# Optimization experiments

Hardware: AMD Instinct MI355X
Metric: run time of the kernel (lower is better)

## Reference

```python
import math
import jax
import jax.numpy as jnp
from jax import lax

D_MODEL = 1024
BATCH = 32
SEQ = 2048
DEPTH = 4

GRID_W = 64
CTX_LEN = 256
N_MIXERS = 4
EPS = 1e-6
ROPE_THETA = 10000.0
Q_BLOCK = 128
NEG_INF = -1e30

MLA_HEADS = 16
MLA_NOPE = 64
MLA_ROPE = 32
MLA_QK = MLA_NOPE + MLA_ROPE
MLA_V = 64
MLA_Q_LORA = 384
MLA_KV_LORA = 256

S5_GROUP = 16
S5_GROUPS = D_MODEL // S5_GROUP
S5_STATE = 64
S5_DT_MIN = 1e-3
S5_DT_MAX = 1e-1

NA_HEADS = 16
NA_HEAD_DIM = D_MODEL // NA_HEADS
NA_WIN_H = 8
NA_WIN_W = 16

GQA_HEADS = 8
GQA_KV_HEADS = 2
GQA_HEAD_DIM = D_MODEL // GQA_HEADS

FFN_HIDDEN = -(-(8 * D_MODEL) // (3 * 256)) * 256


def rmsnorm(x, g):
    xf = x.astype(jnp.float32)
    y = xf * lax.rsqrt(jnp.mean(xf * xf, axis=-1, keepdims=True) + EPS)
    return (y * g.astype(jnp.float32)).astype(x.dtype)


def modulate(x, g, shift, scale):
    return rmsnorm(x, g) * (1 + scale) + shift


def ada_terms(cvec, w, b):
    m = jax.nn.silu(cvec) @ w + b
    return jnp.split(m[..., None, :], 6, axis=-1)


def swiglu(h, w_in, w_out):
    a, b = jnp.split(h @ w_in, 2, axis=-1)
    return (jax.nn.silu(a) * b) @ w_out


def axial_rope_tables(n_tokens, rot_dim):
    t = jnp.arange(n_tokens, dtype=jnp.int32)
    axis_dim = rot_dim // 2
    inv_freq = ROPE_THETA ** (-jnp.arange(0, axis_dim, 2, dtype=jnp.float32) / axis_dim)

    def table(pos):
        ang = pos.astype(jnp.float32)[:, None] * inv_freq[None, :]
        return jnp.cos(ang), jnp.sin(ang)

    return table(t // GRID_W), table(t % GRID_W)


def rotate_pairs(x, cos, sin):
    d2 = x.shape[-1] // 2
    x1, x2 = x[..., :d2], x[..., d2:]
    c, s = cos[:, None, :], sin[:, None, :]
    return jnp.concatenate([x1 * c - x2 * s, x1 * s + x2 * c], axis=-1).astype(x.dtype)


def apply_axial_rope(x, tables):
    (cos_r, sin_r), (cos_c, sin_c) = tables
    half = x.shape[-1] // 2
    return jnp.concatenate([rotate_pairs(x[..., :half], cos_r, sin_r),
                            rotate_pairs(x[..., half:], cos_c, sin_c)], axis=-1)


def ctx_attention(q, k, v):
    B, C, H, dk = q.shape
    Hk = k.shape[2]
    qg = q.reshape(B, C, Hk, H // Hk, dk)
    s = jnp.einsum('bqkgd,bnkd->bkgqn', qg, k).astype(jnp.float32) * (dk ** -0.5)
    p = jax.nn.softmax(s, axis=-1).astype(v.dtype)
    o = jnp.einsum('bkgqn,bnkd->bqkgd', p, v)
    return o.reshape(B, C, H, v.shape[-1])


def latent_attention(q, kc, vc, kl, vl):
    B, S, H, dk = q.shape
    Hk = kl.shape[2]
    G = H // Hk
    dv = vl.shape[-1]
    k = jnp.concatenate([kc, kl], axis=1)
    v = jnp.concatenate([vc, vl], axis=1)
    nb = S // Q_BLOCK
    qb = q.reshape(B, nb, Q_BLOCK, Hk, G, dk).transpose(1, 0, 2, 3, 4, 5)
    scale = dk ** -0.5

    def one_block(qi):
        s = jnp.einsum('bqkgd,bnkd->bkgqn', qi, k).astype(jnp.float32) * scale
        p = jax.nn.softmax(s, axis=-1).astype(v.dtype)
        return jnp.einsum('bkgqn,bnkd->bqkgd', p, v)

    o = lax.map(one_block, qb)
    return o.transpose(1, 0, 2, 3, 4, 5).reshape(B, S, H, dv)


def qk_normed_qkv(h, w_qkv, n_q, n_kv, dh, g_qn, g_kn, tables, need_q):
    B, L, _ = h.shape
    q_cols = n_q * dh
    if need_q:
        z = h @ w_qkv
        q = rmsnorm(z[..., :q_cols].reshape(B, L, n_q, dh), g_qn)
        kv = z[..., q_cols:]
    else:
        q = None
        kv = h @ w_qkv[:, q_cols:]
    k = rmsnorm(kv[..., :n_kv * dh].reshape(B, L, n_kv, dh), g_kn)
    v = kv[..., n_kv * dh:].reshape(B, L, n_kv, dh)
    if tables is not None:
        k = apply_axial_rope(k, tables)
        if need_q:
            q = apply_axial_rope(q, tables)
    return q, k, v


def mla_queries(h, w_in, g_q, w_uq, g_qn, tables):
    B, L, _ = h.shape
    cq = rmsnorm(h @ w_in[:, :MLA_Q_LORA], g_q)
    q = rmsnorm((cq @ w_uq).reshape(B, L, MLA_HEADS, MLA_QK), g_qn)
    if tables is not None:
        q = jnp.concatenate([q[..., :MLA_NOPE], apply_axial_rope(q[..., MLA_NOPE:], tables)], axis=-1)
    return q


def mla_keys_values(h, w_in, g_kv, w_ukv, g_kn, tables):
    B, L, _ = h.shape
    z = h @ w_in[:, MLA_Q_LORA:]
    ckv = rmsnorm(z[..., :MLA_KV_LORA], g_kv)
    k_rope = jnp.broadcast_to(z[..., None, MLA_KV_LORA:], (B, L, MLA_HEADS, MLA_ROPE))
    kv = (ckv @ w_ukv).reshape(B, L, MLA_HEADS, MLA_NOPE + MLA_V)
    k = rmsnorm(jnp.concatenate([kv[..., :MLA_NOPE], k_rope], axis=-1), g_kn)
    if tables is not None:
        k = jnp.concatenate([k[..., :MLA_NOPE], apply_axial_rope(k[..., MLA_NOPE:], tables)], axis=-1)
    return k, kv[..., MLA_NOPE:]


def mla_mixer(hc, hl, w_in, g_q, g_kv, w_uq, w_ukv, g_qn, g_kn, w_o, tables, ctx_out):
    B, S, _ = hl.shape
    kc, vc = mla_keys_values(hc, w_in, g_kv, w_ukv, g_kn, None)
    kl, vl = mla_keys_values(hl, w_in, g_kv, w_ukv, g_kn, tables)
    ql = mla_queries(hl, w_in, g_q, w_uq, g_qn, tables)
    yl = latent_attention(ql, kc, vc, kl, vl).reshape(B, S, MLA_HEADS * MLA_V) @ w_o
    yc = None
    if ctx_out:
        qc = mla_queries(hc, w_in, g_q, w_uq, g_qn, None)
        yc = ctx_attention(qc, kc, vc).reshape(B, hc.shape[1], MLA_HEADS * MLA_V) @ w_o
    return yc, yl


def s5_discretise(a_re, a_im, log_dt, b_re, b_im):
    f32 = jnp.float32
    a_re, a_im = a_re.astype(f32), a_im.astype(f32)
    b_re, b_im = b_re.astype(f32), b_im.astype(f32)
    dt = jnp.exp(log_dt.astype(f32))[:, None]
    mag = jnp.exp(dt * a_re)
    ab_re = mag * jnp.cos(dt * a_im)
    ab_im = mag * jnp.sin(dt * a_im)
    den = a_re * a_re + a_im * a_im
    nr = ab_re - 1.0
    f_re = (nr * a_re + ab_im * a_im) / den
    f_im = (ab_im * a_re - nr * a_im) / den
    bb_re = f_re[..., None] * b_re - f_im[..., None] * b_im
    bb_im = f_re[..., None] * b_im + f_im[..., None] * b_re
    return ab_re, ab_im, bb_re, bb_im


def complex_affine_combine(e1, e2):
    a1r, a1i, b1r, b1i = e1
    a2r, a2i, b2r, b2i = e2
    return (a2r * a1r - a2i * a1i, a2r * a1i + a2i * a1r,
            a2r * b1r - a2i * b1i + b2r, a2r * b1i + a2i * b1r + b2i)


def s5_scan(ab_re, ab_im, bu_re, bu_im, reverse):
    L = bu_re.shape[1]
    a_re = jnp.broadcast_to(ab_re, (1, L) + ab_re.shape)
    a_im = jnp.broadcast_to(ab_im, (1, L) + ab_im.shape)
    _, _, h_re, h_im = lax.associative_scan(complex_affine_combine, (a_re, a_im, bu_re, bu_im),
                                            reverse=reverse, axis=1)
    return h_re, h_im


def s5_drive(u, bb_re, bb_im):
    return (jnp.einsum('blgc,gpc->blgp', u, bb_re), jnp.einsum('blgc,gpc->blgp', u, bb_im))


def s5_readout(h_re, h_im, c_re, c_im):
    return jnp.einsum('blgp,gcp->blgc', h_re, c_re) - jnp.einsum('blgp,gcp->blgc', h_im, c_im)


def s5_glu(y, w_glu):
    g = jax.nn.gelu(y)
    a, b = jnp.split(g @ w_glu, 2, axis=-1)
    return a * jax.nn.sigmoid(b)


def s5_mixer(hc, hl, a_re, a_im, log_dt, b_re, b_im, c_re, c_im, d_skip, w_glu, ctx_out):
    f32 = jnp.float32
    B, S, D = hl.shape
    C = hc.shape[1]
    uc = hc.astype(f32).reshape(B, C, S5_GROUPS, S5_GROUP)
    ul = hl.astype(f32).reshape(B, S, S5_GROUPS, S5_GROUP)
    yl = d_skip.astype(f32) * hl.astype(f32)
    yc = d_skip.astype(f32) * hc.astype(f32) if ctx_out else None
    for direction in range(2):
        reverse = direction == 1
        ab_re, ab_im, bb_re, bb_im = s5_discretise(a_re[direction], a_im[direction], log_dt[direction],
                                                   b_re[direction], b_im[direction])
        cr, ci = c_re[direction].astype(f32), c_im[direction].astype(f32)
        bc_re, bc_im = s5_drive(uc, bb_re, bb_im)
        sc_re, sc_im = s5_scan(ab_re, ab_im, bc_re, bc_im, reverse)
        edge_c = 0 if reverse else C - 1
        h0_re, h0_im = sc_re[:, edge_c], sc_im[:, edge_c]
        bl_re, bl_im = s5_drive(ul, bb_re, bb_im)
        edge_l = S - 1 if reverse else 0
        bl_re = bl_re.at[:, edge_l].add(ab_re * h0_re - ab_im * h0_im)
        bl_im = bl_im.at[:, edge_l].add(ab_re * h0_im + ab_im * h0_re)
        sl_re, sl_im = s5_scan(ab_re, ab_im, bl_re, bl_im, reverse)
        yl = yl + s5_readout(sl_re, sl_im, cr, ci).reshape(B, S, D)
        if ctx_out:
            yc = yc + s5_readout(sc_re, sc_im, cr, ci).reshape(B, C, D)
    out_l = s5_glu(yl.astype(hl.dtype), w_glu)
    out_c = s5_glu(yc.astype(hc.dtype), w_glu) if ctx_out else None
    return out_c, out_l


def na_mixer(hc, hl, w_qkv, g_qn, g_kn, rpb, w_o, ctx_out):
    B, S, _ = hl.shape
    rows = S // GRID_W
    kh = min(NA_WIN_H, rows)
    qc, kc, vc = qk_normed_qkv(hc, w_qkv, NA_HEADS, NA_HEADS, NA_HEAD_DIM, g_qn, g_kn, None, ctx_out)
    ql, kl, vl = qk_normed_qkv(hl, w_qkv, NA_HEADS, NA_HEADS, NA_HEAD_DIM, g_qn, g_kn, None, True)
    grid = (B, rows, GRID_W, NA_HEADS, NA_HEAD_DIM)
    q_grid, k_grid, v_grid = ql.reshape(grid), kl.reshape(grid), vl.reshape(grid)
    j = jnp.arange(GRID_W)
    col_start = jnp.clip(j - NA_WIN_W // 2, 0, GRID_W - NA_WIN_W)
    col_ok = (j[None, :] >= col_start[:, None]) & (j[None, :] < col_start[:, None] + NA_WIN_W)
    col_idx = jnp.clip(j[None, :] - j[:, None] + NA_WIN_W - 1, 0, 2 * NA_WIN_W - 2)
    key_ok = jnp.broadcast_to(col_ok[:, None, :], (GRID_W, kh, GRID_W)).reshape(GRID_W, kh * GRID_W)
# ... rest of the reference not shown
```

## Files before the change

kernel.hip:

```cpp
#include <hip/hip_runtime.h>
#include <hip/hip_cooperative_groups.h>
#include <cstdio>
#include <cstring>
namespace cg = cooperative_groups;

#define DI __device__ __forceinline__
#define LAS __attribute__((address_space(3)))
typedef unsigned short bf16_t;
typedef short bf16x8 __attribute__((ext_vector_type(8)));
typedef short s16x4 __attribute__((ext_vector_type(4)));
typedef float f32x4 __attribute__((ext_vector_type(4)));
typedef float f32x16 __attribute__((ext_vector_type(16)));
typedef unsigned u32x4 __attribute__((ext_vector_type(4)));
typedef unsigned u32x2 __attribute__((ext_vector_type(2)));
typedef __bf16 bf2_t __attribute__((ext_vector_type(2)));
typedef float f2_t __attribute__((ext_vector_type(2)));

constexpr int NB = 32, SEQ = 2048, CTXL = 256, TT = 2304, NR = NB * TT, DM = 1024, FH = 2816;
constexpr float EPS = 1e-6f, LOG2E = 1.4426950408889634f, L2_10000 = 13.287712379549449f;
constexpr int LDS_BYTES = 131072 + 64;

enum { I_X, I_C, I_CTX, I_CCTX, I_ADAW, I_ADAB, I_NMIX, I_NFFN, I_FWIN, I_FWOUT,
       I_MWIN, I_MGQ, I_MGKV, I_MWUQ, I_MWUKV, I_MGQN, I_MGKN, I_MWO,
       I_SARE, I_SAIM, I_SLDT, I_SBRE, I_SBIM, I_SCRE, I_SCIM, I_SD, I_SWGLU,
// ... 342 lines not shown
    const int wave = TIDX >> 6, lane = TIDX & 63;
    for (int row = BIDX * 8 + wave; row < NR; row += gridDim.x * 8) {
        const int b = row / TT, t = row - b * TT;
        if (skipctx && t < CTXL) continue;
        const size_t ro = t < CTXL ? ((size_t)(b * CTXL + t) << 10) : ((size_t)(b * SEQ + t - CTXL) << 10);
        const float* src = (t < CTXL ? ctx_in : lat_in) + ro;
        const float* sh = ada + (size_t)(t < CTXL ? 32 : b) * 6144 + shidx * 1024;
        const float* sc = sh + 1024;
        f32x4 a[4];
        a[0] = *(const f32x4*)(src + lane * 8); a[1] = *(const f32x4*)(src + lane * 8 + 4);
        a[2] = *(const f32x4*)(src + 512 + lane * 8); a[3] = *(const f32x4*)(src + 512 + lane * 8 + 4);
        float ss = 0.f;
#pragma unroll
        for (int i = 0; i < 4; ++i)
#pragma unroll
            for (int j = 0; j < 4; ++j) ss += a[i][j] * a[i][j];
        ss = wsum(ss);
        const float r = rsqrtf(ss * (1.f / 1024.f) + EPS);
        if (copy) {
            float* dst = (t < CTXL ? ctx_out : lat_out) + ro;
            *(f32x4*)(dst + lane * 8) = a[0]; *(f32x4*)(dst + lane * 8 + 4) = a[1];
            *(f32x4*)(dst + 512 + lane * 8) = a[2]; *(f32x4*)(dst + 512 + lane * 8 + 4) = a[3];
        }
#pragma unroll
        for (int hf = 0; hf < 2; ++hf) {
            const int c0 = hf * 512 + lane * 8;
            float y[8];
#pragma unroll
            for (int q = 0; q < 2; ++q) {
                const f32x4 gv = *(const f32x4*)(g + c0 + q * 4), sv = *(const f32x4*)(sc + c0 + q * 4), hv = *(const f32x4*)(sh + c0 + q * 4);
#pragma unroll
                for (int j = 0; j < 4; ++j) y[q * 4 + j] = a[hf * 2 + q][j] * r * gv[j] * (1.f + sv[j]) + hv[j];
            }
            *(u32x4*)(H + ((size_t)row << 10) + c0) = pack8(y);
        }
    }
}

DI void mla_rope8(float* v, int sub, int s) {
    const float pos = (float)((sub < 2) ? (s >> 6) : (s & 63));
    const bool isx2 = sub & 1;
#pragma unroll
    for (int i = 0; i < 8; ++i) {
        const float other = __shfl_xor(v[i], 1);
        const float ang = pos * fexp2(-(float)i * (L2_10000 / 8.f));
        const float c = __cosf(ang), sn = __sinf(ang);
        v[i] = isx2 ? (other * sn + v[i] * c) : (v[i] * c - other * sn);
    }
}

DI void mla_r2(bf16_t* QB, bf16_t* KV, const bf16_t* Z, const float* gqn, const float* gkn) {
    const int TIDX = otid(); const int BIDX = obid(); (void)TIDX; (void)BIDX;
    const int wave = TIDX >> 6, lane = TIDX & 63, hd = lane >> 2, sub = lane & 3;
    for (int row = BIDX * 8 + wave; row < NR; row += gridDim.x * 8) {
        const int b = row / TT, t = row - b * TT; const bool latent = t >= CTXL; const int s = t - CTXL;
        const bf16_t* z = Z + (size_t)row * 768;
        bf16_t* qp = QB + (size_t)row * 1536 + hd * 96;
        bf16_t* kp = KV + (size_t)row * 2560 + hd * 160;
        unsigned zq[3];
#pragma unroll
        for (int i = 0; i < 3; ++i) zq[i] = *(const unsigned*)(z + lane * 6 + 2 * i);
        const u32x2 zk = *(const u32x2*)(z + 384 + lane * 4);
        const u32x4 q0 = *(const u32x4*)(qp + sub * 16), q1 = *(const u32x4*)(qp + sub * 16 + 8), q2 = *(const u32x4*)(qp + 64 + sub * 8);
        const u32x4 k0 = *(const u32x4*)(kp + sub * 16), k1 = *(const u32x4*)(kp + sub * 16 + 8);
        const u32x4 v0 = *(const u32x4*)(kp + 64 + sub * 16), v1 = *(const u32x4*)(kp + 64 + sub * 16 + 8);
        const u32x4 k2 = *(const u32x4*)(z + 640 + sub * 8);
        asm volatile("s_waitcnt vmcnt(0)" ::: "memory");
        float sq0 = 0.f, sk0 = 0.f;
#pragma unroll
        for (int i = 0; i < 3; ++i) { const float a0 = bf_lo(zq[i]), a1 = bf_hi(zq[i]); sq0 += a0 * a0 + a1 * a1; }
        { const float a0 = bf_lo(zk[0]), a1 = bf_hi(zk[0]), a2 = bf_lo(zk[1]), a3 = bf_hi(zk[1]); sk0 = a0 * a0 + a1 * a1 + a2 * a2 + a3 * a3; }
        sq0 = wsum(sq0); sk0 = wsum(sk0);
        const float rq0 = rsqrtf(sq0 * (1.f / 384.f) + EPS), rk0 = rsqrtf(sk0 * (1.f / 256.f) + EPS);
        float qn[16], qr[8], kn[16], kr[8], vv[16];
        unpack8(q0, qn); unpack8(q1, qn + 8); unpack8(q2, qr);
        unpack8(k0, kn); unpack8(k1, kn + 8); unpack8(k2, kr);
        unpack8(v0, vv); unpack8(v1, vv + 8);
#pragma unroll
        for (int i = 0; i < 16; ++i) { qn[i] *= rq0; kn[i] *= rk0; vv[i] *= rk0; }
#pragma unroll
        for (int i = 0; i < 8; ++i) qr[i] *= rq0;
        float sq = 0.f, sk = 0.f;
#pragma unroll
        for (int i = 0; i < 16; ++i) { sq += qn[i] * qn[i]; sk += kn[i] * kn[i]; }
#pragma unroll
        for (int i = 0; i < 8; ++i) { sq += qr[i] * qr[i]; sk += kr[i] * kr[i]; }
        sq += __shfl_xor(sq, 1); sq += __shfl_xor(sq, 2);
        sk += __shfl_xor(sk, 1); sk += __shfl_xor(sk, 2);
        const float rq = rsqrtf(sq * (1.f / 96.f) + EPS), rk = rsqrtf(sk * (1.f / 96.f) + EPS);
#pragma unroll
        for (int i = 0; i < 16; ++i) { qn[i] *= rq * gqn[sub * 16 + i]; kn[i] *= rk * gkn[sub * 16 + i]; }
#pragma unroll
        for (int i = 0; i < 8; ++i) { qr[i] *= rq * gqn[64 + sub * 8 + i]; kr[i] *= rk * gkn[64 + sub * 8 + i]; }
        if (latent) { mla_rope8(qr, sub, s); mla_rope8(kr, sub, s); }
        *(u32x4*)(qp + sub * 16) = pack8(qn); *(u32x4*)(qp + sub * 16 + 8) = pack8(qn + 8); *(u32x4*)(qp + 64 + sub * 8) = pack8(qr);
        *(u32x4*)(kp + sub * 16) = pack8(kn); *(u32x4*)(kp + sub * 16 + 8) = pack8(kn + 8); *(u32x4*)(kp + 64 + sub * 8) = pack8(kr);
        *(u32x4*)(kp + 96 + sub * 16) = pack8(vv); *(u32x4*)(kp + 96 + sub * 16 + 8) = pack8(vv + 8);
    }
}

template <int HD, int LPH, int ROPE>
DI void headnorm_phase(bf16_t* X, int stride, int nq, int koff, int nk, const float* gq, const float* gk) {
    const int TIDX = otid(); const int BIDX = obid(); (void)TIDX; (void)BIDX;
    constexpr int HPP = 64 / LPH;
    const int wave = TIDX >> 6, lane = TIDX & 63, sub = lane % LPH, hl = lane / LPH;
    for (int row = BIDX * 8 + wave; row < NR; row += gridDim.x * 8) {
        const int b = row / TT, t = row - b * TT; const bool latent = t >= CTXL; const int s = t - CTXL;
        for (int pass = 0; pass < 2; ++pass) {
            const int nh = pass ? nk : nq, base = pass ? koff : 0; const float* g = pass ? gk : gq;
            for (int h0 = 0; h0 < nh; h0 += HPP) {
                const int hd = h0 + hl; const bool act = hd < nh;
                bf16_t* ptr = X + (size_t)row * stride + base + hd * HD + sub * 16;
                u32x4 u0 = (u32x4){0, 0, 0, 0}, u1 = (u32x4){0, 0, 0, 0};
                if (act) { u0 = *(const u32x4*)ptr; u1 = *(const u32x4*)(ptr + 8); }
                float v[16]; unpack8(u0, v); unpack8(u1, v + 8);
                float ss = 0.f;
#pragma unroll
                for (int i = 0; i < 16; ++i) ss += v[i] * v[i];
#pragma unroll
                for (int o = 1; o < LPH; o <<= 1) ss += __shfl_xor(ss, o);
                const float rr = rsqrtf(ss * (1.f / HD) + EPS);
#pragma unroll
                for (int i = 0; i < 16; ++i) v[i] *= rr * g[sub * 16 + i];
                if (ROPE) {
                    if (latent) {
                        const int axis = sub >> 2; const bool isx2 = (sub >> 1) & 1;
                        const float pos = (float)(axis ? (s & 63) : (s >> 6));
#pragma unroll
                        for (int i = 0; i < 16; ++i) {
                            const float other = __shfl_xor(v[i], 2);
                            const int fi = (sub & 1) * 16 + i;
                            const float ang = pos * fexp2(-(float)fi * (L2_10000 / 32.f));
                            const float c = __cosf(ang), sn = __sinf(ang);
                            v[i] = isx2 ? (other * sn + v[i] * c) : (v[i] * c - other * sn);
                        }
                    }
                }
                if (act) { *(u32x4*)ptr = pack8(v); *(u32x4*)(ptr + 8) = pack8(v + 8); }
            }
        }
    }
}

struct AttnArgs { const bf16_t* Q; const bf16_t* K; const bf16_t* V; bf16_t* O; int qs, qh, ks, kh, vs, vh, nheads, gshift, ctx_out; const float* rpb; float sc; };

template <int DK, int DV, int NA>
DI void attn_phase(LAS unsigned char* lds, const AttnArgs a) {
    const int TIDX = otid(); const int BIDX = obid(); (void)TIDX; (void)BIDX;
    constexpr int KROW = DK * 2 + 16, VROW = DV * 2 + 16;
    constexpr int KBUF = 64 * KROW, VBUF = 64 * VROW;
    constexpr int OFFK = 0, OFFV = 2 * KBUF, OFFR = OFFV + 2 * VBUF;
    constexpr int KCH = DK / 8, VCH = DV / 8, NKC = 64 * KCH, NVC = 64 * VCH;
    constexpr int KPT = (NKC + 511) / 512, VPT = (NVC + 511) / 512;
    const int tid = TIDX, wave = __builtin_amdgcn_readfirstlane(tid >> 6), lane = tid & 63, r = lane & 31, hh = lane >> 5;
    const int i16 = lane & 15, tq = i16 >> 2, tp = i16 & 3, blk = (lane >> 4) & 1;
    const int nlat = NB * a.nheads * 8, ntot = nlat + (a.ctx_out ? NB * a.nheads : 0);
    LAS float* rpbL = (LAS float*)(lds + OFFR);
    for (int item = BIDX; item < ntot; item += gridDim.x) {
        int b, h, qb = 0; const bool isctx = item >= nlat;
        if (!isctx) { qb = item & 7; const int bh = item >> 3; h = bh % a.nheads; b = bh / a.nheads; }
        else { const int bh = item - nlat; h = bh % a.nheads; b = bh / a.nheads; }
        const int hk = h >> a.gshift;
        const size_t rb = (size_t)b * TT;
        const bf16_t* Kb = a.K + hk * a.kh; const bf16_t* Vb = a.V + hk * a.vh;
        int ntiles = isctx ? 4 : 36, rlo = 0, wi = 0, wr0 = 0, c0 = 0;
        if (NA) {
            if (!isctx) { const int i0 = qb * 4; rlo = clampi(i0 - 4, 0, 24); const int rhi = clampi(i0 - 1, 0, 24) + 8; ntiles = 4 + rhi - rlo;
                wi = i0 + (wave >> 1); wr0 = clampi(wi - 4, 0, 24); c0 = (wave & 1) * 32; }
            if (tid < 465) rpbL[tid] = a.rpb[h * 465 + tid] * LOG2E;
        }
        const size_t qrow = rb + (isctx ? 0 : 256 + qb * 256) + wave * 32 + r;
        bf16x8 qf[DK / 16];
#pragma unroll
        for (int k0 = 0; k0 < DK / 16; ++k0) qf[k0] = *(const bf16x8*)(a.Q + qrow * a.qs + h * a.qh + k0 * 16 + hh * 8);
        u32x4 kreg[KPT], vreg[VPT];
#define ATT_TILE_ROW(j) ((NA && (j) >= 4) ? rb + 256 + (size_t)(rlo + (j) - 4) * 64 : rb + (size_t)(j) * 64)
#define ATT_GLOAD(j) do { const size_t _tr = ATT_TILE_ROW(j); \
        _Pragma("unroll") for (int _i = 0; _i < KPT; ++_i) { const int _c = tid + _i * 512; if (_c < NKC) { const int _row = _c / KCH, _cc = _c - _row * KCH; kreg[_i] = *(const u32x4*)(Kb + (_tr + _row) * a.ks + _cc * 8); } } \
        _Pragma("unroll") for (int _i = 0; _i < VPT; ++_i) { const int _c = tid + _i * 512; if (_c < NVC) { const int _row = _c / VCH, _cc = _c - _row * VCH; vreg[_i] = *(const u32x4*)(Vb + (_tr + _row) * a.vs + _cc * 8); } } } while (0)
#define ATT_LSTORE(buf) do { \
        _Pragma("unroll") for (int _i = 0; _i < KPT; ++_i) { const int _c = tid + _i * 512; if (_c < NKC) { const int _row = _c / KCH, _cc = _c - _row * KCH; *(LAS u32x4*)(lds + OFFK + (buf) * KBUF + _row * KROW + _cc * 16) = kreg[_i]; } } \
        _Pragma("unroll") for (int _i = 0; _i < VPT; ++_i) { const int _c = tid + _i * 512; if (_c < NVC) { const int _row = _c / VCH, _cc = _c - _row * VCH; *(LAS u32x4*)(lds + OFFV + (buf) * VBUF + _row * VROW + _cc * 16) = vreg[_i]; } } } while (0)
        ATT_GLOAD(0); ATT_LSTORE(0);
        __syncthreads();
        f32x16 o[DV / 32];
#pragma unroll
        for (int d = 0; d < DV / 32; ++d)
#pragma unroll
            for (int i = 0; i < 16; ++i) o[d][i] = 0.f;
        float m_run = -1e30f, lsum = 0.f;
        for (int j = 0; j < ntiles; ++j) {
            const bool more = j + 1 < ntiles;
            if (more) ATT_GLOAD(j + 1);
            bool active = true; int kr = 0;
            if (NA && j >= 4) { kr = rlo + j - 4; active = (kr >= wr0) && (kr < wr0 + 8); }
            if (active) {
                const LAS unsigned char* Kt = lds + OFFK + (j & 1) * KBUF;
                const LAS unsigned char* Vt = lds + OFFV + (j & 1) * VBUF;
                f32x16 s[2];
#pragma unroll
                for (int kb = 0; kb < 2; ++kb) {
#pragma unroll
                    for (int i = 0; i < 16; ++i) s[kb][i] = 0.f;
#pragma unroll
                    for (int k0 = 0; k0 < DK / 16; ++k0) {
                        const bf16x8 kf = *(const LAS bf16x8*)(Kt + (kb * 32 + r) * KROW + k0 * 32 + hh * 16);
                        s[kb] = __builtin_amdgcn_mfma_f32_32x32x16_bf16(kf, qf[k0], s[kb], 0, 0, 0);
                    }
                }
                float mx = m_run;
                if (NA && j >= 4) {
                    const int ri = kr - wi + 7, qj = c0 + r, cs = clampi(qj - 8, 0, 48);
#pragma unroll
                    for (int kb = 0; kb < 2; ++kb)
#pragma unroll
                        for (int i = 0; i < 16; ++i) {
                            const int kj = kb * 32 + (i & 3) + 8 * (i >> 2) + 4 * hh;
                            const bool valid = (kj >= cs) && (kj < cs + 16);
                            const int ci = clampi(kj - qj + 15, 0, 30);
                            const float bias = rpbL[ri * 31 + ci];
                            const float x = valid ? s[kb][i] * a.sc + bias : -1e30f;
                            s[kb][i] = x; mx = fmaxf(mx, x);
                        }
                } else {
#pragma unroll
                    for (int kb = 0; kb < 2; ++kb)
#pragma unroll
                        for (int i = 0; i < 16; ++i) { const float x = s[kb][i] * a.sc; s[kb][i] = x; mx = fmaxf(mx, x); }
                }
                mx = fmaxf(mx, __shfl_xor(mx, 32));
                const float alpha = fexp2(m_run - mx);
                m_run = mx; lsum *= alpha;
#pragma unroll
                for (int d = 0; d < DV / 32; ++d)
#pragma unroll
                    for (int i = 0; i < 16; ++i) o[d][i] *= alpha;
#pragma unroll
                for (int kb = 0; kb < 2; ++kb)
#pragma unroll
                    for (int i = 0; i < 16; ++i) { const float pp = fexp2(s[kb][i] - mx); lsum += pp; s[kb][i] = pp; }
#pragma unroll
                for (int kb = 0; kb < 2; ++kb)
#pragma unroll
                    for (int st = 0; st < 2; ++st) {
                        const u32x4 pu = (u32x4){pk_bf16(s[kb][8 * st], s[kb][8 * st + 1]), pk_bf16(s[kb][8 * st + 2], s[kb][8 * st + 3]),
                                                 pk_bf16(s[kb][8 * st + 4], s[kb][8 * st + 5]), pk_bf16(s[kb][8 * st + 6], s[kb][8 * st + 7])};
                        const bf16x8 pf = __builtin_bit_cast(bf16x8, pu);
#pragma unroll
                        for (int d = 0; d < DV / 32; ++d) {
                            const LAS unsigned char* ad = Vt + (kb * 32 + 16 * st + 4 * hh + tq) * VROW + (d * 32 + 16 * blk + 4 * tp) * 2;
                            const s16x4 lo = __builtin_amdgcn_ds_read_tr16_b64_v4i16((LAS s16x4*)ad);
                            const s16x4 hi = __builtin_amdgcn_ds_read_tr16_b64_v4i16((LAS s16x4*)(ad + 8 * VROW));
                            const bf16x8 vf = __builtin_shufflevector(lo, hi, 0, 1, 2, 3, 4, 5, 6, 7);
                            o[d] = __builtin_amdgcn_mfma_f32_32x32x16_bf16(vf, pf, o[d], 0, 0, 0);
                        }
                    }
            }
            if (more) ATT_LSTORE((j + 1) & 1);
            __syncthreads();
        }
        lsum += __shfl_xor(lsum, 32);
        const float inv = frcp(lsum);
        bf16_t* orow = a.O + (qrow << 10) + h * DV;
#pragma unroll
        for (int d = 0; d < DV / 32; ++d)
#pragma unroll
            for (int g = 0; g < 4; ++g)
                *(u32x2*)(orow + d * 32 + 8 * g + 4 * hh) = (u32x2){pk_bf16(o[d][4 * g] * inv, o[d][4 * g + 1] * inv), pk_bf16(o[d][4 * g + 2] * inv, o[d][4 * g + 3] * inv)};
#undef ATT_TILE_ROW
#undef ATT_GLOAD
#undef ATT_LSTORE
    }
}

DI void s5_scan_phase(LAS unsigned char* lds, const Params& p, bf16_t* H, float* YF) {
    const int TIDX = otid(); const int BIDX = obid(); (void)TIDX; (void)BIDX;
    const int wave = __builtin_amdgcn_readfirstlane(TIDX >> 6), lane = TIDX & 63;
    LAS float* BU = (LAS float*)(lds + wave * 12800);
    LAS bf16_t* Hh = (LAS bf16_t*)(lds + wave * 12800 + 8448);
    const int l15 = lane & 15, l4 = lane >> 4;
    for (int item = BIDX * 8 + wave; item < NB * 64; item += gridDim.x * 8) {
        const int g = item & 63, b = item >> 6;
        const float dsk = p.in[I_SD][g * 16 + l15];
        for (int dir = 0; dir < 2; ++dir) {
            const int pg = dir * 64 + g;
            const float dt = __expf(p.in[I_SLDT][pg]);
            const float* are = p.in[I_SARE] + pg * 64; const float* aim = p.in[I_SAIM] + pg * 64;
            float abr, abi;
            { const float ar = are[lane], ai = aim[lane]; const float mag = __expf(dt * ar); abr = mag * __cosf(dt * ai); abi = mag * __sinf(dt * ai); }
            bf16x8 bfr[8], cfr[4];
#pragma unroll
            for (int nt = 0; nt < 8; ++nt) {
                const int st = (nt & 3) * 16 + l15;
                const float ar = are[st], ai = aim[st]; const float mag = __expf(dt * ar);
                const float er = mag * __cosf(dt * ai), ei = mag * __sinf(dt * ai);
                const float den = ar * ar + ai * ai, nr = er - 1.f;
                const float fre = (nr * ar + ei * ai) / den, fim = (ei * ar - nr * ai) / den;
                float bb[8];
#pragma unroll
                for (int j = 0; j < 8; ++j) bb[j] = 0.f;
                if (lane < 32) {
                    const float* br = p.in[I_SBRE] + ((size_t)pg * 64 + st) * 16 + l4 * 8; const float* bi = p.in[I_SBIM] + ((size_t)pg * 64 + st) * 16 + l4 * 8;
#pragma unroll
                    for (int j = 0; j < 8; ++j) bb[j] = (nt < 4) ? (fre * br[j] - fim * bi[j]) : (fre * bi[j] + fim * br[j]);
                }
                bfr[nt] = __builtin_bit_cast(bf16x8, pack8(bb));
            }
#pragma unroll
            for (int kk = 0; kk < 4; ++kk) {
                const int k = (kk & 1) * 32 + l4 * 8;
                const float* cp = (kk < 2 ? p.in[I_SCRE] : p.in[I_SCIM]) + ((size_t)pg * 16 + l15) * 64 + k;
                float cc[8];
#pragma unroll
                for (int j = 0; j < 8; ++j) cc[j] = (kk < 2) ? cp[j] : -cp[j];
                cfr[kk] = __builtin_bit_cast(bf16x8, pack8(cc));
            }
            float hr = 0.f, hi = 0.f;
            for (int j = 0; j < 144; ++j) {
                const int tb = dir ? (j < 16 ? 16 * (15 - j) : 256 + 16 * (143 - j)) : 16 * j;
                const size_t row0 = (size_t)b * TT + tb;
                bf16x8 uf = (bf16x8){0, 0, 0, 0, 0, 0, 0, 0};
                if (lane < 32) uf = *(const bf16x8*)(H + ((row0 + l15) << 10) + g * 16 + l4 * 8);
#pragma unroll
                for (int nt = 0; nt < 8; ++nt) {
                    const f32x4 acc = __builtin_amdgcn_mfma_f32_16x16x32_bf16(uf, bfr[nt], (f32x4){0.f, 0.f, 0.f, 0.f}, 0, 0, 0);
#pragma unroll
                    for (int i = 0; i < 4; ++i) BU[(l4 * 4 + i) * 132 + nt * 16 + l15] = acc[i];
                }
                float bur[16], bui[16];
#pragma unroll
                for (int tt = 0; tt < 16; ++tt) { bur[tt] = BU[tt * 132 + lane]; bui[tt] = BU[tt * 132 + 64 + lane]; }
                if (dir) {
#pragma unroll
                    for (int tt = 15; tt >= 0; --tt) {
                        const float nhr = abr * hr - abi * hi + bur[tt], nhi = abr * hi + abi * hr + bui[tt];
                        hr = nhr; hi = nhi;
                        const unsigned pr = pk_bf16(hr, hi);
                        Hh[tt * 136 + lane] = (bf16_t)(pr & 0xffffu); Hh[tt * 136 + 64 + lane] = (bf16_t)(pr >> 16);
                    }
                } else {
#pragma unroll
                    for (int tt = 0; tt < 16; ++tt) {
                        const float nhr = abr * hr - abi * hi + bur[tt], nhi = abr * hi + abi * hr + bui[tt];
                        hr = nhr; hi = nhi;
                        const unsigned pr = pk_bf16(hr, hi);
                        Hh[tt * 136 + lane] = (bf16_t)(pr & 0xffffu); Hh[tt * 136 + 64 + lane] = (bf16_t)(pr >> 16);
                    }
                }
                f32x4 ya = (f32x4){0.f, 0.f, 0.f, 0.f};
#pragma unroll
                for (int kk = 0; kk < 4; ++kk) {
                    const bf16x8 af = *(const LAS bf16x8*)(Hh + l15 * 136 + kk * 32 + l4 * 8);
                    ya = __builtin_amdgcn_mfma_f32_16x16x32_bf16(af, cfr[kk], ya, 0, 0, 0);
                }
                if (dir == 0) {
#pragma unroll
                    for (int i = 0; i < 4; ++i) YF[((row0 + l4 * 4 + i) << 10) + g * 16 + l15] = ya[i];
                } else {
#pragma unroll
                    for (int i = 0; i < 4; ++i) {
                        const size_t o = ((row0 + l4 * 4 + i) << 10) + g * 16 + l15;
                        const float u = __uint_as_float(((unsigned)H[o]) << 16);
                        const float y = gelu_tanh(dsk * u + YF[o] + ya[i]);
                        H[o] = (bf16_t)(pk_bf16(y, 0.f) & 0xffffu);
                    }
                }
            }
        }
    }
}

#define XB_TMO      128
#define XB_XCNT(j)  (256  + 64 * (j))
#define XB_XSUB(j)  (1280 + 64 * (j))
#define XB_XGEN(j)  (2304 + 64 * (j))
#define XB_TOP      3328
#define XB_TOPGEN   3392
#define XCD_BAR_WORDS 3456
#define XB_SPIN_CAP (1u << 18)
DI unsigned xb_ld(unsigned* p)              { return __hip_atomic_load(p, __ATOMIC_RELAXED, __HIP_MEMORY_SCOPE_AGENT); }
DI unsigned xb_add(unsigned* p, unsigned v) { return __hip_atomic_fetch_add(p, v, __ATOMIC_RELAXED, __HIP_MEMORY_SCOPE_AGENT); }
DI unsigned xb_xcc_id() { return (unsigned)__builtin_amdgcn_s_getreg((3 << 11) | 20) & 0xFu; }
#define XB_SPIN(cond, bar) do { unsigned _sp = 0; while (cond) { __builtin_amdgcn_s_sleep(1); \
    if ((++_sp & 255u) == 0u) { if (xb_ld(&(bar)[XB_TMO])) break; if (_sp > XB_SPIN_CAP) { atomicAdd(&(bar)[XB_TMO], 1u); break; } } } } while (0)
struct XcdBarrier { unsigned* bar; unsigned x; volatile LAS unsigned* st; };
DI XcdBarrier xcd_barrier_post(unsigned* bar, volatile LAS unsigned* st) {
    XcdBarrier b; b.bar = bar; b.x = xb_xcc_id(); b.st = st;
    if (threadIdx.x == 0) (void)xb_add(&bar[XB_XCNT(b.x)], 1u);
    return b;
}
DI void xcd_barrier_complete(unsigned* bar, unsigned x, unsigned& nloc, unsigned& nx) {
    const unsigned G = gridDim.x * gridDim.y * gridDim.z;
    unsigned sum, cnt, mine, sp = 0u;
    for (;;) {
        sum = 0u; cnt = 0u; mine = 0u;
#pragma unroll
        for (unsigned j = 0; j < 16; ++j) { const unsigned c = xb_ld(&bar[XB_XCNT(j)]); sum += c; cnt += (c > 0u) ? 1u : 0u; mine = (j == x) ? c : mine; }
        if (sum == G) break;
        __builtin_amdgcn_s_sleep(1);
        if ((++sp & 255u) == 0u) { if (xb_ld(&bar[XB_TMO])) break; if (sp > XB_SPIN_CAP) { atomicAdd(&bar[XB_TMO], 1u); break; } }
    }
    nloc = mine > 0u ? mine : 1u; nx = cnt > 0u ? cnt : 1u;
}
DI void xcd_barrier(const XcdBarrier& b) {
    asm volatile("s_waitcnt vmcnt(0)" ::: "memory");
    __syncthreads();
    if (threadIdx.x == 0) {
        unsigned* bar = b.bar;
        __builtin_amdgcn_s_waitcnt(0);
        unsigned nloc = b.st[0], nx = b.st[1];
        if (nloc == 0u) { xcd_barrier_complete(bar, b.x, nloc, nx); b.st[0] = nloc; b.st[1] = nx; }
        const unsigned old = xb_add(&bar[XB_XSUB(b.x)], 1u);
        const unsigned gen = old / nloc;
        if (old + 1u == (gen + 1u) * nloc) {
            __builtin_amdgcn_fence(__ATOMIC_RELEASE, "agent");
            asm volatile("s_waitcnt vmcnt(0)" ::: "memory");
            const unsigned og = xb_add(&bar[XB_TOP], 1u);
            const unsigned tg = og / nx;
            if (og + 1u == (tg + 1u) * nx) xb_add(&bar[XB_TOPGEN], 1u);
            else XB_SPIN(xb_ld(&bar[XB_TOPGEN]) == tg, bar);
            __builtin_amdgcn_fence(__ATOMIC_ACQUIRE, "agent");
            xb_add(&bar[XB_XGEN(b.x)], 1u);
            asm volatile("s_waitcnt vmcnt(0)" ::: "memory");
        } else {
// ... 140 lines not shown
```

Baseline: 12.73 ms.

## Software-pipeline attention: overlap next-tile QK with current PV, split K/V prefetch

```diff
diff --git a/kernel.hip b/kernel.hip
--- a/kernel.hip
+++ b/kernel.hip
@@ -518,13 +518,14 @@
     constexpr int OFFK = 0, OFFV = 2 * KBUF, OFFR = OFFV + 2 * VBUF;
     constexpr int KCH = DK / 8, VCH = DV / 8, NKC = 64 * KCH, NVC = 64 * VCH;
     constexpr int KPT = (NKC + 511) / 512, VPT = (NVC + 511) / 512;
+    constexpr int NK0 = DK / 16, NQG = NK0 / 2;
     const int tid = TIDX, wave = __builtin_amdgcn_readfirstlane(tid >> 6), lane = tid & 63, r = lane & 31, hh = lane >> 5;
     const int i16 = lane & 15, tq = i16 >> 2, tp = i16 & 3, blk = (lane >> 4) & 1;
     const int nlat = NB * a.nheads * 8, ntot = nlat + (a.ctx_out ? NB * a.nheads : 0);
     LAS float* rpbL = (LAS float*)(lds + OFFR);
     for (int item = BIDX; item < ntot; item += gridDim.x) {
         int b, h, qb = 0; const bool isctx = item >= nlat;
-        if (!isctx) { qb = item & 7; const int bh = item >> 3; h = bh % a.nheads; b = bh / a.nheads; }
+        if (!isctx) { const int R = item >> 8, u = item & 255; const int qp = (R * 8 + (u & 7)) * 4 + (u >> 6); qb = (u >> 3) & 7; h = qp % a.nheads; b = qp / a.nheads; }
         else { const int bh = item - nlat; h = bh % a.nheads; b = bh / a.nheads; }
         const int hk = h >> a.gshift;
         const size_t rb = (size_t)b * TT;
@@ -533,7 +534,7 @@
         if (NA) {
             if (!isctx) { const int i0 = qb * 4; rlo = clampi(i0 - 4, 0, 24); const int rhi = clampi(i0 - 1, 0, 24) + 8; ntiles = 4 + rhi - rlo;
                 wi = i0 + (wave >> 1); wr0 = clampi(wi - 4, 0, 24); c0 = (wave & 1) * 32; }
-            if (tid < 465) rpbL[tid] = a.rpb[h * 465 + tid] * LOG2E;
+            if (tid < 465) rpbL[64 + tid] = a.rpb[h * 465 + tid] * LOG2E;
         }
         const size_t qrow = rb + (isctx ? 0 : 256 + qb * 256) + wave * 32 + r;
         bf16x8 qf[DK / 16];
@@ -541,89 +542,99 @@
         for (int k0 = 0; k0 < DK / 16; ++k0) qf[k0] = *(const bf16x8*)(a.Q + qrow * a.qs + h * a.qh + k0 * 16 + hh * 8);
         u32x4 kreg[KPT], vreg[VPT];
 #define ATT_TILE_ROW(j) ((NA && (j) >= 4) ? rb + 256 + (size_t)(rlo + (j) - 4) * 64 : rb + (size_t)(j) * 64)
-#define ATT_GLOAD(j) do { const size_t _tr = ATT_TILE_ROW(j); \
-        _Pragma("unroll") for (int _i = 0; _i < KPT; ++_i) { const int _c = tid + _i * 512; if (_c < NKC) { const int _row = _c / KCH, _cc = _c - _row * KCH; kreg[_i] = *(const u32x4*)(Kb + (_tr + _row) * a.ks + _cc * 8); } } \
+#define ATT_GLOADK(j) do { const size_t _tr = ATT_TILE_ROW(j); \
+        _Pragma("unroll") for (int _i = 0; _i < KPT; ++_i) { const int _c = tid + _i * 512; if (_c < NKC) { const int _row = _c / KCH, _cc = _c - _row * KCH; kreg[_i] = *(const u32x4*)(Kb + (_tr + _row) * a.ks + _cc * 8); } } } while (0)
+#define ATT_GLOADV(j) do { const size_t _tr = ATT_TILE_ROW(j); \
         _Pragma("unroll") for (int _i = 0; _i < VPT; ++_i) { const int _c = tid + _i * 512; if (_c < NVC) { const int _row = _c / VCH, _cc = _c - _row * VCH; vreg[_i] = *(const u32x4*)(Vb + (_tr + _row) * a.vs + _cc * 8); } } } while (0)
-#define ATT_LSTORE(buf) do { \
-        _Pragma("unroll") for (int _i = 0; _i < KPT; ++_i) { const int _c = tid + _i * 512; if (_c < NKC) { const int _row = _c / KCH, _cc = _c - _row * KCH; *(LAS u32x4*)(lds + OFFK + (buf) * KBUF + _row * KROW + _cc * 16) = kreg[_i]; } } \
+#define ATT_LSTOREK(buf) do { \
+        _Pragma("unroll") for (int _i = 0; _i < KPT; ++_i) { const int _c = tid + _i * 512; if (_c < NKC) { const int _row = _c / KCH, _cc = _c - _row * KCH; *(LAS u32x4*)(lds + OFFK + (buf) * KBUF + _row * KROW + _cc * 16) = kreg[_i]; } } } while (0)
+#define ATT_LSTOREV(buf) do { \
         _Pragma("unroll") for (int _i = 0; _i < VPT; ++_i) { const int _c = tid + _i * 512; if (_c < NVC) { const int _row = _c / VCH, _cc = _c - _row * VCH; *(LAS u32x4*)(lds + OFFV + (buf) * VBUF + _row * VROW + _cc * 16) = vreg[_i]; } } } while (0)
-        ATT_GLOAD(0); ATT_LSTORE(0);
+#define ATT_KFRAG(buf, idx) (*(const LAS bf16x8*)(lds + OFFK + (buf) * KBUF + (((idx) / NK0) * 32 + r) * KROW + ((idx) % NK0) * 32 + hh * 16))
+#define ATT_QK(dst, buf) do { \
+        _Pragma("unroll") for (int _x = 0; _x < 2 * NK0; ++_x) { const bf16x8 kf = ATT_KFRAG(buf, _x); \
+            dst[_x / NK0] = __builtin_amdgcn_mfma_f32_32x32x16_bf16(kf, qf[_x % NK0], (_x % NK0) == 0 ? zero16 : dst[_x / NK0], 0, 0, 0); } } while (0)
+#define ATT_ACTIVE(j) (!(NA && (j) >= 4) || ((rlo + (j) - 4 >= wr0) && (rlo + (j) - 4 < wr0 + 8)))
+#define ATT_TILE(j, S, SN) do { \
+        if ((j) + 2 < ntiles) ATT_GLOADK((j) + 2); \
+        if ((j) + 1 < ntiles) ATT_GLOADV((j) + 1); \
+        if (ATT_ACTIVE(j)) { \
+            const int nb = ((j) + 1) & 1; \
+            const LAS unsigned char* Vt = lds + OFFV + ((j) & 1) * VBUF; \
+            bf16x8 kfr[2][NQG]; \
+            _Pragma("unroll") for (int q = 0; q < NQG; ++q) kfr[0][q] = ATT_KFRAG(nb, q); \
+            float mx = m_run; \
+            if (NA && (j) >= 4) { \
+                const int kr = rlo + (j) - 4; \
+                const int ri = kr - wi + 7, qj = c0 + r, cs = clampi(qj - 8, 0, 48); \
+                const LAS float* bp = rpbL + 64 + ri * 31 + (4 * hh - qj + 15); \
+                const int vb = 4 * hh - cs; \
+                _Pragma("unroll") for (int kb = 0; kb < 2; ++kb) \
+                    _Pragma("unroll") for (int i = 0; i < 16; ++i) { \
+                        const int ci = kb * 32 + (i & 3) + 8 * (i >> 2); \
+                        const bool valid = (unsigned)(vb + ci) < 16u; \
+                        const float x = valid ? __builtin_fmaf(S[kb][i], a.sc, bp[ci]) : -1e30f; \
+                        S[kb][i] = x; mx = fmaxf(mx, x); } \
+                mx = fmaxf(mx, __shfl_xor(mx, 32)); \
+            } else { \
+                float mr = -1e30f; \
+                _Pragma("unroll") for (int kb = 0; kb < 2; ++kb) \
+                    _Pragma("unroll") for (int i = 0; i < 16; ++i) mr = fmaxf(mr, S[kb][i]); \
+                mr = fmaxf(mr, __shfl_xor(mr, 32)); \
+                mx = fmaxf(mx, mr * a.sc); \
+            } \
+            if (__any(mx != m_run)) { \
+                const float alpha = fexp2(m_run - mx); \
+                lsum *= alpha; \
+                _Pragma("unroll") for (int d = 0; d < DV / 32; ++d) \
+                    _Pragma("unroll") for (int i = 0; i < 16; ++i) o[d][i] *= alpha; \
+            } \
+            m_run = mx; \
+            __builtin_amdgcn_sched_barrier(0); \
+            _Pragma("unroll") for (int grp = 0; grp < 4; ++grp) { \
+                const int kb = grp >> 1, st = grp & 1; \
+                if (grp < 3) { _Pragma("unroll") for (int q = 0; q < NQG; ++q) kfr[(grp + 1) & 1][q] = ATT_KFRAG(nb, (grp + 1) * NQG + q); } \
+                bf16x8 vf[DV / 32]; \
+                _Pragma("unroll") for (int d = 0; d < DV / 32; ++d) { \
+                    const LAS unsigned char* ad = Vt + (kb * 32 + 16 * st + 4 * hh + tq) * VROW + (d * 32 + 16 * blk + 4 * tp) * 2; \
+                    const s16x4 lo = __builtin_amdgcn_ds_read_tr16_b64_v4i16((LAS s16x4*)ad); \
+                    const s16x4 hi = __builtin_amdgcn_ds_read_tr16_b64_v4i16((LAS s16x4*)(ad + 8 * VROW)); \
+                    vf[d] = __builtin_shufflevector(lo, hi, 0, 1, 2, 3, 4, 5, 6, 7); } \
+                _Pragma("unroll") for (int q = 0; q < NQG; ++q) { const int idx = grp * NQG + q; \
+                    SN[idx / NK0] = __builtin_amdgcn_mfma_f32_32x32x16_bf16(kfr[grp & 1][q], qf[idx % NK0], (idx % NK0) == 0 ? zero16 : SN[idx / NK0], 0, 0, 0); } \
+                __builtin_amdgcn_sched_barrier(0); \
+                float pp[8]; \
+                _Pragma("unroll") for (int i = 0; i < 8; ++i) { \
+                    pp[i] = (NA && (j) >= 4) ? fexp2(S[kb][8 * st + i] - mx) : fexp2(__builtin_fmaf(S[kb][8 * st + i], a.sc, -mx)); lsum += pp[i]; } \
+                const bf16x8 pf = __builtin_bit_cast(bf16x8, pack8(pp)); \
+                __builtin_amdgcn_sched_barrier(0); \
+                _Pragma("unroll") for (int d = 0; d < DV / 32; ++d) o[d] = __builtin_amdgcn_mfma_f32_32x32x16_bf16(vf[d], pf, o[d], 0, 0, 0); \
+                __builtin_amdgcn_sched_barrier(0); \
+            } \
+        } else { \
+            ATT_QK(SN, ((j) + 1) & 1); \
+        } \
+        if ((j) + 2 < ntiles) ATT_LSTOREK((j) & 1); \
+        if ((j) + 1 < ntiles) ATT_LSTOREV(((j) + 1) & 1); \
+        __syncthreads(); } while (0)
+        ATT_GLOADK(0); ATT_GLOADV(0); ATT_LSTOREK(0); ATT_LSTOREV(0);
+        ATT_GLOADK(1); ATT_LSTOREK(1);
         __syncthreads();
         f32x16 o[DV / 32];
 #pragma unroll
         for (int d = 0; d < DV / 32; ++d)
 #pragma unroll
             for (int i = 0; i < 16; ++i) o[d][i] = 0.f;
+        f32x16 zero16;
+#pragma unroll
+        for (int i = 0; i < 16; ++i) zero16[i] = 0.f;
         float m_run = -1e30f, lsum = 0.f;
-        for (int j = 0; j < ntiles; ++j) {
-            const bool more = j + 1 < ntiles;
-            if (more) ATT_GLOAD(j + 1);
-            bool active = true; int kr = 0;
-            if (NA && j >= 4) { kr = rlo + j - 4; active = (kr >= wr0) && (kr < wr0 + 8); }
-            if (active) {
-                const LAS unsigned char* Kt = lds + OFFK + (j & 1) * KBUF;
-                const LAS unsigned char* Vt = lds + OFFV + (j & 1) * VBUF;
-                f32x16 s[2];
-#pragma unroll
-                for (int kb = 0; kb < 2; ++kb) {
-#pragma unroll
-                    for (int i = 0; i < 16; ++i) s[kb][i] = 0.f;
-#pragma unroll
-                    for (int k0 = 0; k0 < DK / 16; ++k0) {
-                        const bf16x8 kf = *(const LAS bf16x8*)(Kt + (kb * 32 + r) * KROW + k0 * 32 + hh * 16);
-                        s[kb] = __builtin_amdgcn_mfma_f32_32x32x16_bf16(kf, qf[k0], s[kb], 0, 0, 0);
-                    }
-                }
-                float mx = m_run;
-                if (NA && j >= 4) {
-                    const int ri = kr - wi + 7, qj = c0 + r, cs = clampi(qj - 8, 0, 48);
-#pragma unroll
-                    for (int kb = 0; kb < 2; ++kb)
-#pragma unroll
-                        for (int i = 0; i < 16; ++i) {
-                            const int kj = kb * 32 + (i & 3) + 8 * (i >> 2) + 4 * hh;
-                            const bool valid = (kj >= cs) && (kj < cs + 16);
-                            const int ci = clampi(kj - qj + 15, 0, 30);
-                            const float bias = rpbL[ri * 31 + ci];
-                            const float x = valid ? s[kb][i] * a.sc + bias : -1e30f;
-                            s[kb][i] = x; mx = fmaxf(mx, x);
-                        }
-                } else {
-#pragma unroll
-                    for (int kb = 0; kb < 2; ++kb)
-#pragma unroll
-                        for (int i = 0; i < 16; ++i) { const float x = s[kb][i] * a.sc; s[kb][i] = x; mx = fmaxf(mx, x); }
-                }
-                mx = fmaxf(mx, __shfl_xor(mx, 32));
-                const float alpha = fexp2(m_run - mx);
-                m_run = mx; lsum *= alpha;
-#pragma unroll
-                for (int d = 0; d < DV / 32; ++d)
-#pragma unroll
-                    for (int i = 0; i < 16; ++i) o[d][i] *= alpha;
-#pragma unroll
-                for (int kb = 0; kb < 2; ++kb)
-#pragma unroll
-                    for (int i = 0; i < 16; ++i) { const float pp = fexp2(s[kb][i] - mx); lsum += pp; s[kb][i] = pp; }
-#pragma unroll
-                for (int kb = 0; kb < 2; ++kb)
-#pragma unroll
-                    for (int st = 0; st < 2; ++st) {
-                        const u32x4 pu = (u32x4){pk_bf16(s[kb][8 * st], s[kb][8 * st + 1]), pk_bf16(s[kb][8 * st + 2], s[kb][8 * st + 3]),
-                                                 pk_bf16(s[kb][8 * st + 4], s[kb][8 * st + 5]), pk_bf16(s[kb][8 * st + 6], s[kb][8 * st + 7])};
-                        const bf16x8 pf = __builtin_bit_cast(bf16x8, pu);
-#pragma unroll
-                        for (int d = 0; d < DV / 32; ++d) {
-                            const LAS unsigned char* ad = Vt + (kb * 32 + 16 * st + 4 * hh + tq) * VROW + (d * 32 + 16 * blk + 4 * tp) * 2;
-                            const s16x4 lo = __builtin_amdgcn_ds_read_tr16_b64_v4i16((LAS s16x4*)ad);
-                            const s16x4 hi = __builtin_amdgcn_ds_read_tr16_b64_v4i16((LAS s16x4*)(ad + 8 * VROW));
-                            const bf16x8 vf = __builtin_shufflevector(lo, hi, 0, 1, 2, 3, 4, 5, 6, 7);
-                            o[d] = __builtin_amdgcn_mfma_f32_32x32x16_bf16(vf, pf, o[d], 0, 0, 0);
-                        }
-                    }
-            }
-            if (more) ATT_LSTORE((j + 1) & 1);
-            __syncthreads();
+        f32x16 s[2], sn[2];
+        ATT_QK(s, 0);
+        __syncthreads();
+        for (int j = 0; j < ntiles; j += 2) {
+            ATT_TILE(j, s, sn);
+            if (j + 1 < ntiles) ATT_TILE(j + 1, sn, s);
         }
         lsum += __shfl_xor(lsum, 32);
         const float inv = frcp(lsum);
@@ -634,8 +645,14 @@
             for (int g = 0; g < 4; ++g)
                 *(u32x2*)(orow + d * 32 + 8 * g + 4 * hh) = (u32x2){pk_bf16(o[d][4 * g] * inv, o[d][4 * g + 1] * inv), pk_bf16(o[d][4 * g + 2] * inv, o[d][4 * g + 3] * inv)};
 #undef ATT_TILE_ROW
-#undef ATT_GLOAD
-#undef ATT_LSTORE
+#undef ATT_GLOADK
+#undef ATT_GLOADV
+#undef ATT_LSTOREK
+#undef ATT_LSTOREV
+#undef ATT_KFRAG
+#undef ATT_QK
+#undef ATT_ACTIVE
+#undef ATT_TILE
     }
 }
 
```

After: 12.63 ms. About the same (-0.7%).
